# Kernel optimization log

Measured on AMD Instinct MI355X. Metric: run time of the kernel, lower is better.

## Reference

```python
import math
import jax
import jax.numpy as jnp
from jax import lax
import numpy as np


D_MODEL = 1024
BATCH = 8
SEQ = 4096
DEPTH = 2

GRID_W = 64
CTX_LEN = 256
EPS = 1e-6
ROPE_BASE = 10000.0

BR_WIDTH = D_MODEL // 2
A_DK = 128
A_DV = 128
A_HEADS = BR_WIDTH // A_DK
A_WIDTH = A_HEADS * A_DV
A_CONV = 5
A_CHUNK = 64
B_HD = 64
B_Q_HEADS = BR_WIDTH // B_HD
B_KV_HEADS = B_Q_HEADS // 4
B_WIDTH = B_Q_HEADS * B_HD
WINDOW = 128
B_BLOCK = 128
C_HD = 128
C_HEADS = BR_WIDTH // C_HD
C_WIDTH = C_HEADS * C_HD
C_CHUNK = 64
N_BRANCH = 3

SPLIT_SIZES = (3 * A_WIDTH, A_WIDTH, 2 * A_HEADS, 2 * A_HEADS,
               B_Q_HEADS * B_HD, 2 * B_KV_HEADS * B_HD, B_WIDTH,
               3 * C_WIDTH, C_WIDTH, N_BRANCH * D_MODEL)
SPLIT_POINTS = tuple(int(v) for v in np.cumsum(SPLIT_SIZES)[:-1])
IN_WIDTH = int(sum(SPLIT_SIZES))


def rms_norm(x, w):
    xf = x.astype(jnp.float32)
    y = xf * lax.rsqrt(jnp.mean(xf * xf, axis=-1, keepdims=True) + EPS)
    return (y * w.astype(jnp.float32)).astype(x.dtype)


def l2_normalize(x):
    xf = x.astype(jnp.float32)
    return xf * lax.rsqrt(jnp.sum(xf * xf, axis=-1, keepdims=True) + EPS)


def to_heads(x, h):
    b, t, _ = x.shape
    return x.reshape(b, t, h, -1).transpose(0, 2, 1, 3)


def from_heads(x):
    b, h, t, d = x.shape
    return x.transpose(0, 2, 1, 3).reshape(b, t, h * d)


def flip_t(a):
    return jnp.flip(a, axis=2)


def rope_angles(pos, n_freq):
    inv = ROPE_BASE ** (-jnp.arange(n_freq, dtype=jnp.float32) / n_freq)
    return pos[:, None] * inv[None, :]


def apply_rot(x, ang):
    x1, x2 = jnp.split(x, 2, axis=-1)
    cos = jnp.cos(ang).astype(x.dtype)
    sin = jnp.sin(ang).astype(x.dtype)
    return jnp.concatenate([x1 * cos - x2 * sin, x1 * sin + x2 * cos], axis=-1)


def apply_axial(x, ang_r, ang_c):
    half = x.shape[-1] // 2
    return jnp.concatenate([apply_rot(x[..., :half], ang_r), apply_rot(x[..., half:], ang_c)], axis=-1)


def short_conv(x, w):
    k = w.shape[0]
    p = k // 2
    return lax.conv_general_dilated(x, w[:, None, :].astype(x.dtype), window_strides=(1,),
                                    padding=[(p, p)], dimension_numbers=('NWC', 'WIO', 'NWC'),
                                    feature_group_count=x.shape[-1])


def gated_delta_chunk(q, k, v, g, beta, s0):
    b, h, t, dk = q.shape
    dv = v.shape[-1]
    c = A_CHUNK
    n = t // c
    q = q.reshape(b, h, n, c, dk)
    k = k.reshape(b, h, n, c, dk)
    v = v.reshape(b, h, n, c, dv)
    g = jnp.cumsum(g.reshape(b, h, n, c), axis=-1)
    beta = beta.reshape(b, h, n, c)
    incl = jnp.tril(jnp.ones((c, c), dtype=bool))
    strict = jnp.tril(jnp.ones((c, c), dtype=bool), -1)
    decay = jnp.exp(jnp.where(incl, g[..., :, None] - g[..., None, :], -jnp.inf))
    kb = k * beta[..., None]
    lmat = jnp.where(strict, jnp.einsum('bhnid,bhnjd->bhnij', kb, k) * decay, 0.0)
    eye = jnp.eye(c, dtype=jnp.float32)
    tinv = lax.linalg.triangular_solve(lmat + eye, jnp.broadcast_to(eye, lmat.shape),
                                       left_side=True, lower=True)
    u = jnp.einsum('bhnij,bhnjd->bhnid', tinv, v * beta[..., None])
    w = jnp.einsum('bhnij,bhnjd->bhnid', tinv, kb * jnp.exp(g)[..., None])
    qk = jnp.einsum('bhnid,bhnjd->bhnij', q, k) * decay
    q_dec = q * jnp.exp(g)[..., None]
    g_last = g[..., -1]
    k_tail = k * jnp.exp(g_last[..., None] - g)[..., None]

    def step(state, inp):
        u_n, w_n, qk_n, qd_n, kt_n, gl_n = inp
        v_new = u_n - jnp.einsum('bhcd,bhde->bhce', w_n, state)
        o_n = jnp.einsum('bhcd,bhde->bhce', qd_n, state) + jnp.einsum('bhij,bhje->bhie', qk_n, v_new)
        state = state * jnp.exp(gl_n)[..., None, None] + jnp.einsum('bhcd,bhce->bhde', kt_n, v_new)
        return state, o_n

    mv = lambda a: jnp.moveaxis(a, 2, 0)
    s_fin, o = lax.scan(step, s0, (mv(u), mv(w), mv(qk), mv(q_dec), mv(k_tail), mv(g_last)))
    return jnp.moveaxis(o, 0, 2).reshape(b, h, t, dv), s_fin


def delta_prep(qkv, b_raw, a_raw, conv_w, a_log, dt_bias):
    qkv = jax.nn.silu(short_conv(qkv, conv_w))
    q, k, v = jnp.split(qkv, 3, axis=-1)
    q = l2_normalize(to_heads(q, A_HEADS)) * (A_DK ** -0.5)
    k = l2_normalize(to_heads(k, A_HEADS))
    v = to_heads(v, A_HEADS).astype(jnp.float32)
    beta = jax.nn.sigmoid(b_raw.astype(jnp.float32)).transpose(0, 2, 1)
    g = -jnp.exp(a_log.astype(jnp.float32))[None, :, None] * jax.nn.softplus(
        (a_raw.astype(jnp.float32) + dt_bias.astype(jnp.float32)).transpose(0, 2, 1))
    return q, k, v, beta, g


def bidir_delta(q, k, v, beta, g, s0_f, s0_b):
    h = A_HEADS
    o_f, s_f = gated_delta_chunk(q, k, v, g[:, :h], beta[:, :h], s0_f)
    o_b, s_b = gated_delta_chunk(flip_t(q), flip_t(k), flip_t(v), flip_t(g[:, h:]), flip_t(beta[:, h:]), s0_b)
    return o_f + flip_t(o_b), s_f, s_b


def gated_head_rmsnorm(o, z, w):
    o = o * lax.rsqrt(jnp.mean(o * o, axis=-1, keepdims=True) + EPS) * w.astype(jnp.float32)
    return (from_heads(o) * jax.nn.silu(z.astype(jnp.float32))).astype(z.dtype)


def window_attention(q, k, v, k_ctx, v_ctx, sink):
    b, t, hq, dh = q.shape
    hkv = k.shape[2]
    grp = hq // hkv
    blk = B_BLOCK
    nb = t // blk
    l = k_ctx.shape[1]
    scale = dh ** -0.5
    qb = q.reshape(b, nb, blk, hkv, grp, dh)
    pad = ((0, 0), (blk, blk), (0, 0), (0, 0))
    kp = jnp.pad(k, pad).reshape(b, nb + 2, blk, hkv, dh)
    vp = jnp.pad(v, pad).reshape(b, nb + 2, blk, hkv, dh)
    kw = jnp.concatenate([kp[:, :-2], kp[:, 1:-1], kp[:, 2:]], axis=2)
    vw = jnp.concatenate([vp[:, :-2], vp[:, 1:-1], vp[:, 2:]], axis=2)
    s_win = jnp.einsum('bnqhgd,bnkhd->bnhgqk', qb, kw).astype(jnp.float32) * scale
    s_ctx = jnp.einsum('bnqhgd,blhd->bnhgql', qb, k_ctx).astype(jnp.float32) * scale
    rel = jnp.arange(3 * blk)[None, :] - blk - jnp.arange(blk)[:, None]
    kpos = jnp.arange(nb)[:, None] * blk - blk + jnp.arange(3 * blk)[None, :]
    valid = (jnp.abs(rel) <= WINDOW)[None] & ((kpos >= 0) & (kpos < t))[:, None, :]
    s_win = jnp.where(valid[None, :, None, None], s_win, -jnp.inf)
    sink_s = jnp.broadcast_to(sink.astype(jnp.float32).reshape(1, 1, hkv, grp, 1, 1), s_win.shape[:-1] + (1,))
    p = jax.nn.softmax(jnp.concatenate([sink_s, s_ctx, s_win], axis=-1), axis=-1)
    p_ctx = p[..., 1:1 + l].astype(v.dtype)
    p_win = p[..., 1 + l:].astype(v.dtype)
    o = (jnp.einsum('bnhgql,blhd->bnqhgd', p_ctx, v_ctx)
         + jnp.einsum('bnhgqk,bnkhd->bnqhgd', p_win, vw))
    return o.reshape(b, t, hq * dh)


def context_attention(q, k, v, sink):
    b, l, hq, dh = q.shape
    hkv = k.shape[2]
    grp = hq // hkv
    qg = q.reshape(b, l, hkv, grp, dh)
    s = jnp.einsum('bqhgd,bkhd->bhgqk', qg, k).astype(jnp.float32) * (dh ** -0.5)
    sink_s = jnp.broadcast_to(sink.astype(jnp.float32).reshape(1, hkv, grp, 1, 1), s.shape[:-1] + (1,))
    p = jax.nn.softmax(jnp.concatenate([sink_s, s], axis=-1), axis=-1)[..., 1:]
    o = jnp.einsum('bhgqk,bkhd->bqhgd', p.astype(v.dtype), v)
    return o.reshape(b, l, hq * dh)


def retention_chunk(q, k, v, log_gamma, s0):
    b, h, t, dk = q.shape
    dv = v.shape[-1]
    c = C_CHUNK
    n = t // c
    q = q.reshape(b, h, n, c, dk)
    k = k.reshape(b, h, n, c, dk)
    v = v.reshape(b, h, n, c, dv)
    idx = jnp.arange(c, dtype=jnp.float32)
    lg = log_gamma.astype(jnp.float32)[:, None]
    incl = jnp.tril(jnp.ones((c, c), dtype=bool))
    dmask = jnp.exp(jnp.where(incl, (idx[:, None] - idx[None, :]) * lg[:, :, None], -jnp.inf))
    o_inner = jnp.einsum('bhnij,bhnje->bhnie',
                         jnp.einsum('bhnid,bhnjd->bhnij', q, k) * dmask[None, :, None], v)
    q_dec = q * jnp.exp((idx + 1.0) * lg)[None, :, None, :, None]
    k_dec = k * jnp.exp((c - 1.0 - idx) * lg)[None, :, None, :, None]
    chunk_dec = jnp.exp(c * lg)[None, :, :, None]

    def step(state, inp):
        qd_n, kd_n, v_n = inp
        o_n = jnp.einsum('bhcd,bhde->bhce', qd_n, state)
        state = state * chunk_dec + jnp.einsum('bhcd,bhce->bhde', kd_n, v_n)
        return state, o_n

    mv = lambda a: jnp.moveaxis(a, 2, 0)
    s_fin, o_cross = lax.scan(step, s0, (mv(q_dec), mv(k_dec), mv(v)))
    o = o_inner + jnp.moveaxis(o_cross, 0, 2)
    return o.reshape(b, h, t, dv), s_fin


def retention_prep(qkv, ang):
    q, k, v = jnp.split(qkv, 3, axis=-1)
    q = to_heads(q, C_HEADS).astype(jnp.float32)
    k = to_heads(k, C_HEADS).astype(jnp.float32) * (C_HD ** -0.5)
    v = to_heads(v, C_HEADS).astype(jnp.float32)
    if ang is not None:
        q = apply_rot(q, ang)
        k = apply_rot(k, ang)
    return q, k, v


def bidir_retention(q, k, v, log_gamma, s0_f, s0_b):
    h = C_HEADS
    o_f, s_f = retention_chunk(q, k, v, log_gamma[:h], s0_f)
    o_b, s_b = retention_chunk(flip_t(q), flip_t(k), flip_t(v), log_gamma[h:], s0_b)
    return o_f + flip_t(o_b), s_f, s_b


def retention_out(o, z, w):
    mu = jnp.mean(o, axis=-1, keepdims=True)
    var = jnp.mean(jnp.square(o - mu), axis=-1, keepdims=True)
    o = from_heads((o - mu) * lax.rsqrt(var + EPS)) * w.astype(jnp.float32)
    return (o * jax.nn.silu(z.astype(jnp.float32))).astype(z.dtype)


def merge_branches(y_a, y_b, y_c, logits, w_br, w_o):
    g_a, g_b, g_c = jnp.split(jax.nn.sigmoid(logits), 3, axis=-1)
    merged = g_a * (y_a @ w_br[0]) + g_b * (y_b @ w_br[1]) + g_c * (y_c @ w_br[2])
    return merged @ w_o

# ... rest of the reference not shown
```

## Files before the change

kernel.hip:

```cpp
#ifndef CPU_EMU
#include <hip/hip_runtime.h>
#include <hip/hip_cooperative_groups.h>
#include <cstdio>
#include <cstdint>
namespace cg = cooperative_groups;
#define DEVI __device__ __forceinline__
#define HD __host__ __device__ __forceinline__
#define CFENCE() asm volatile("" ::: "memory")
#define LAUNDER(x) asm volatile("" : "+v"(x))
#define SCHEDB() __builtin_amdgcn_sched_barrier(0)
#else
#define CFENCE() do {} while (0)
#define LAUNDER(x) do {} while (0)
#define SCHEDB() do {} while (0)
#include <cstring>
#include <cmath>
#include <cstdio>
#include <cstdint>
#include <cstddef>
#define DEVI inline
#define HD inline
#endif

#ifndef CPU_EMU
// ... 78 lines not shown
constexpr size_t WS_BQ = WS_CQKV + al1((size_t)MT * 1536 * 2);
constexpr size_t WS_PA = WS_BQ + al1((size_t)MT * 512 * 2);
constexpr size_t WS_PC = WS_PA + al1((size_t)MT * 512 * 2);
constexpr size_t WS_T = WS_PC + al1((size_t)MT * 512 * 2);
constexpr size_t WS_GC = WS_T + al1((size_t)(MT / 64) * 8 * 8192);
constexpr size_t WS_TRET = WS_GC + al1((size_t)MT * 8 * 4);
constexpr size_t WS_BKV = WS_TRET + al1((size_t)2 * SEQ * 64 * 4);
constexpr size_t WS_HALO = WS_BKV + al1((size_t)MT * 256 * 2);
constexpr size_t WS_END = WS_HALO + al1((size_t)(MT / 64) * 4 * 1536 * 2);
constexpr size_t WS_PB1 = WS_BKV;
static_assert(WS_PB1 + (size_t)2 * ML * 512 * 2 <= (size_t)512 * MiB, "layer-1 backward parks");
static_assert((size_t)2 * MT * 512 * 2 <= (size_t)ML * DM * 4, "layer-0 backward parks in d_out");
static_assert(WS_CQKV + (size_t)MT * NMG * 2 <= WS_T, "gate tile overlay");

static_assert(WS_END <= (size_t)512 * MiB, "workspace");

struct Params {
    const float *x, *c, *ctx, *c_ctx, *w_ada, *b_ada, *norm_w, *w_in, *a_conv_w, *a_log, *a_dt_bias, *a_norm_w, *b_sink, *c_decay, *c_norm_w, *w_branch, *w_out, *final_norm_w;
    float* out; unsigned char* ws;
    int ph_lo, ph_hi;
};

#ifdef CPU_EMU
inline float u2f(unsigned u) { float f; memcpy(&f, &u, 4); return f; }
inline unsigned f2u(float f) { unsigned u; memcpy(&u, &f, 4); return u; }
#else
DEVI float u2f(unsigned u) { return __uint_as_float(u); }
DEVI unsigned f2u(float f) { return __float_as_uint(f); }
#endif
DEVI float bf2f(bf16_t h) { return u2f((unsigned)h << 16); }
DEVI bf16_t f2bf(float f) { unsigned u = f2u(f); return (bf16_t)((u + 0x7fffu + ((u >> 16) & 1u)) >> 16); }
#ifndef CPU_EMU
typedef float f32x2_t __attribute__((ext_vector_type(2))); typedef __bf16 bf16x2_t __attribute__((ext_vector_type(2)));
__device__ __forceinline__ unsigned pk2(float lo, float hi) { const f32x2_t v = {lo, hi}; const bf16x2_t b = __builtin_convertvector(v, bf16x2_t); return __builtin_bit_cast(unsigned, b); }
#else
DEVI unsigned pk2(float lo, float hi) { return (unsigned)f2bf(lo) | ((unsigned)f2bf(hi) << 16); }
#endif
DEVI float lo16(unsigned w) { return u2f(w << 16); }
DEVI float hi16(unsigned w) { return u2f(w & 0xffff0000u); }
DEVI float sigmoidf_(float x) { return 1.0f / (1.0f + expf(-x)); }
DEVI float siluf_(float x) { return x / (1.0f + expf(-x)); }
DEVI float softplusf_(float x) { return x > 20.f ? x : log1pf(expf(x)); }
DEVI void unpack8(const U4& w, float* v) { v[0] = lo16(w.x); v[1] = hi16(w.x); v[2] = lo16(w.y); v[3] = hi16(w.y); v[4] = lo16(w.z); v[5] = hi16(w.z); v[6] = lo16(w.w); v[7] = hi16(w.w); }
DEVI U4 pack8(const float* v) { U4 w; w.x = pk2(v[0], v[1]); w.y = pk2(v[2], v[3]); w.z = pk2(v[4], v[5]); w.w = pk2(v[6], v[7]); return w; }

struct Ctx { int tid, bid, nblk; };
struct TI { long id, n; };
DEVI TI thread_info(const Ctx& c) {
    const int wave = c.tid >> 6, lane = c.tid & 63;
    return TI{((long)wave * c.nblk + c.bid) * 64 + lane, (long)c.nblk * 512};
}

struct Views {
    float *MOD, *WAB, *TAX, *TRET, *GC; bf16_t *W1, *WZ, *WM, *WB, *WO; float *G, *BETA, *CTX1; bf16_t *XN, *AQKV, *CQKV, *BQ, *BKV, *PA, *PC, *Y, *Z, *L, *MRG, *T, *HALO;
    bf16_t *PAb[2], *PCb[2];
};
DEVI Views make_views(unsigned char* ws, float* outbuf = nullptr) {
    Views v;
    v.MOD = (float*)(ws + WS_MOD); v.WAB = (float*)(ws + WS_WAB); v.TAX = (float*)(ws + WS_TAX); v.TRET = (float*)(ws + WS_TRET); v.GC = (float*)(ws + WS_GC); v.W1 = (bf16_t*)(ws + WS_W1); v.WZ = (bf16_t*)(ws + WS_WZ); v.WM = (bf16_t*)(ws + WS_WM); v.WB = (bf16_t*)(ws + WS_WB); v.WO = (bf16_t*)(ws + WS_WO);
    v.G = (float*)(ws + WS_G); v.BETA = (float*)(ws + WS_BETA); v.CTX1 = (float*)(ws + WS_CTX1);
    v.XN = (bf16_t*)(ws + WS_XN); v.AQKV = (bf16_t*)(ws + WS_AQKV); v.CQKV = (bf16_t*)(ws + WS_CQKV); v.BQ = (bf16_t*)(ws + WS_BQ); v.BKV = (bf16_t*)(ws + WS_BKV);
    v.PA = (bf16_t*)(ws + WS_PA); v.PC = (bf16_t*)(ws + WS_PC); v.Y = v.AQKV; v.Z = v.CQKV; v.L = v.CQKV; v.MRG = v.XN; v.T = (bf16_t*)(ws + WS_T); v.HALO = (bf16_t*)(ws + WS_HALO);
    v.PAb[0] = (bf16_t*)outbuf; v.PCb[0] = (bf16_t*)outbuf + (size_t)MT * 512; v.PAb[1] = (bf16_t*)(ws + WS_PB1); v.PCb[1] = (bf16_t*)(ws + WS_PB1) + (size_t)ML * 512;
    return v;
}

HD int map_g1(int n) { return n < 1536 ? n : (n < 2048 ? 2064 + (n - 1536) : (n < 2304 ? 2576 + (n - 2048) : 3344 + (n - 2304))); }
HD int map_z(int n) { return n < 512 ? 1536 + n : (n < 1024 ? 2832 + (n - 512) : 4880 + (n - 1024)); }

DEVI float wave_sum(float v, int lane) {
#pragma unroll
    for (int o = 32; o >= 1; o >>= 1) v += shfl_f(v, lane ^ o);
    return v;
}
template <int W> DEVI float grp_sum(float v, int lane) {
#pragma unroll
    for (int o = W / 2; o >= 1; o >>= 1) v += shfl_f(v, lane ^ o);
    return v;
}
DEVI f32x4 ldg4(const float* p) { f32x4 v; __builtin_memcpy(&v, p, 16); return v; }
DEVI void stg4(float* p, const f32x4& v) { __builtin_memcpy(p, &v, 16); }

DEVI void prep_tile(const Ctx& cx, LQ unsigned char* lds, const float* src, int ld, int srccol0, int k0, bf16_t* dst, int K, int n0) {
    LQ float* tl = (LQ float*)lds; const int tid = cx.tid;
    { const int r = tid >> 4, c4 = (tid & 15) * 4;
#pragma unroll
      for (int rr = 0; rr < 64; rr += 32) { const f32x4 w = ldg4(src + (size_t)(k0 + r + rr) * ld + srccol0 + c4);
#pragma unroll
          for (int e = 0; e < 4; ++e) tl[(r + rr) * 65 + c4 + e] = w[e]; } }
    SYNC();
    { const int n = tid >> 3, kc = (tid & 7) * 8; float a[8];
#pragma unroll
      for (int e = 0; e < 8; ++e) a[e] = tl[(kc + e) * 65 + n];
      *(U4*)(dst + (size_t)(n0 + n) * K + k0 + kc) = pack8(a); }
    SYNC();
}
DEVI void phase_prep_w(const Ctx& cx, const Params& p, LQ unsigned char* lds, int l) {
    const Views v = make_views(p.ws);
    constexpr int T1 = (N1 / 64) * 16, TZ = (NZ / 64) * 16, TM = (NMG / 64) * 16, TB = 3 * 16 * 8, TO = 16 * 16, TL = T1 + TZ + TM + TB + TO;
    for (int t = cx.bid; t < TL; t += cx.nblk) {
        int r = t;
        const float* win = p.w_in + (size_t)l * DM * INW;
        if (r < T1) { const int nt = r / 16, kt = r % 16; prep_tile(cx, lds, win, INW, map_g1(nt * 64), kt * 64, v.W1, DM, nt * 64); continue; } r -= T1;
        if (r < TZ) { const int nt = r / 16, kt = r % 16; prep_tile(cx, lds, win, INW, map_z(nt * 64), kt * 64, v.WZ, DM, nt * 64); continue; } r -= TZ;
        if (r < TM) { const int nt = r / 16, kt = r % 16; prep_tile(cx, lds, win, INW, 5392 + nt * 64, kt * 64, v.WM, DM, nt * 64); continue; } r -= TM;
        if (r < TB) { const int br = r / 128, r2 = r % 128, nt = r2 / 8, kt = r2 % 8; prep_tile(cx, lds, p.w_branch + ((size_t)l * 3 + br) * 512 * DM, DM, nt * 64, kt * 64, v.WB + (size_t)br * DM * 512, 512, nt * 64); continue; } r -= TB;
        { const int nt = r / 16, kt = r % 16; prep_tile(cx, lds, p.w_out + (size_t)l * DM * DM, DM, nt * 64, kt * 64, v.WO, DM, nt * 64); }
    }
}
DEVI void phase_prep(const Ctx& cx, const Params& p, LQ unsigned char* lds) {
    const Views v = make_views(p.ws); const TI ti = thread_info(cx);
    phase_prep_w(cx, p, lds, 0);
    long tb = ti.id; LAUNDER(tb);
    for (long i = tb; i < (long)NLAYER * 16 * DM; i += ti.n) { const int l = (int)(i / (16 * DM)), j = (int)((i / DM) % 16), k = (int)(i % DM); v.WAB[i] = p.w_in[((size_t)l * DM + k) * INW + 2048 + j]; }
    LAUNDER(tb);
    for (long i = tb; i < 64 * 16; i += ti.n) { const int pos = (int)(i >> 4), f = (int)(i & 15); const float ang = (float)pos * powf(10000.0f, -(float)f / 16.0f); v.TAX[i] = cosf(ang); v.TAX[1024 + i] = sinf(ang); }
    LAUNDER(tb);
    for (long i = tb; i < (long)SEQ * 64; i += ti.n) { const int pos = (int)(i >> 6), f = (int)(i & 63); const float ang = (float)pos * powf(10000.0f, -(float)f / 64.0f); v.TRET[i] = cosf(ang); v.TRET[(size_t)SEQ * 64 + i] = sinf(ang); }
    const long nmod = (long)NLAYER * (NB + 1) * 3072;
    LAUNDER(tb);
    for (long i = tb; i < nmod; i += ti.n) {
        const int l = (int)(i / ((NB + 1) * 3072)), rem = (int)(i % ((NB + 1) * 3072)), b = rem / 3072, n = rem % 3072;
        const float* cv = b < NB ? p.c + (size_t)b * DM : p.c_ctx;
        const float* w = p.w_ada + (size_t)l * DM * 3072 + n;
        float acc = 0.f;
#pragma unroll 8
        for (int k = 0; k < DM; ++k) { const float cvk = cv[k]; acc += (cvk / (1.0f + FEXP(-cvk))) * w[(size_t)k * 3072]; }
        v.MOD[i] = acc + p.b_ada[l * 3072 + n];
    }
}

DEVI const float* xrow_in(const Params& p, const Views& v, int layer, int m) {
    if (layer == 0) return m < ML ? p.x + (size_t)m * DM : p.ctx + (size_t)(m - ML) * DM;
    return m < ML ? p.out + (size_t)m * DM : v.CTX1 + (size_t)(m - ML) * DM;
}
DEVI void phase_norm(const Ctx& cx, const Params& p, int layer) {
    const Views v = make_views(p.ws);
    const int wave = RFL(cx.tid >> 6), lane = cx.tid & 63;
    const float* nw = p.norm_w + layer * DM; const float* wab = v.WAB + (size_t)layer * 16 * DM;
    for (int qd = wave * cx.nblk + cx.bid; qd < MT / 4; qd += 8 * cx.nblk) {
        f32x4 xv[4][4];
#pragma unroll
        for (int r = 0; r < 4; ++r) { const int m = 4 * qd + r; const float* xr = xrow_in(p, v, layer, m); float ss = 0.f;
#pragma unroll
            for (int j = 0; j < 4; ++j) { xv[r][j] = ldg4(xr + 256 * j + 4 * lane); ss += xv[r][j][0] * xv[r][j][0] + xv[r][j][1] * xv[r][j][1] + xv[r][j][2] * xv[r][j][2] + xv[r][j][3] * xv[r][j][3]; }
            ss = wave_sum(ss, lane);
            const float rr = 1.0f / sqrtf(ss * (1.0f / DM) + EPSF);
            const int b = m < ML ? m / SEQ : NB; const float* mod = v.MOD + ((size_t)layer * (NB + 1) + b) * 3072;
#pragma unroll
            for (int j = 0; j < 4; ++j) { const int k0 = 256 * j + 4 * lane; const f32x4 n4 = ldg4(nw + k0), s4 = ldg4(mod + 1024 + k0), h4 = ldg4(mod + k0);
#pragma unroll
                for (int e = 0; e < 4; ++e) xv[r][j][e] = xv[r][j][e] * rr * n4[e] * (1.0f + s4[e]) + h4[e];
                unsigned long long w = (unsigned long long)pk2(xv[r][j][0], xv[r][j][1]) | ((unsigned long long)pk2(xv[r][j][2], xv[r][j][3]) << 32);
                *(unsigned long long*)(v.XN + (size_t)m * DM + k0) = w; } }
        float mine[4] = {0.f, 0.f, 0.f, 0.f};
#pragma unroll 2
        for (int jj = 0; jj < 16; ++jj) { float a[4] = {0.f, 0.f, 0.f, 0.f};
#pragma unroll
            for (int j = 0; j < 4; ++j) { const f32x4 w4 = ldg4(wab + jj * DM + 256 * j + 4 * lane);
#pragma unroll
                for (int r = 0; r < 4; ++r) a[r] += xv[r][j][0] * w4[0] + xv[r][j][1] * w4[1] + xv[r][j][2] * w4[2] + xv[r][j][3] * w4[3]; }
#pragma unroll
            for (int r = 0; r < 4; ++r) { a[r] = wave_sum(a[r], lane); if (lane == jj) mine[r] = a[r]; } }
#pragma unroll
        for (int r = 0; r < 4; ++r) { const size_t m = (size_t)4 * qd + r;
            if (lane < 8) v.BETA[m * 8 + lane] = sigmoidf_(mine[r]);
            else if (lane < 16) v.G[m * 8 + lane - 8] = -expf(p.a_log[layer * 8 + lane - 8]) * softplusf_(mine[r] + p.a_dt_bias[layer * 8 + lane - 8]); }
    }
}

template <int PRB = 0> DEVI void phase_conv(const Ctx& cx, const Params& p, int layer) {
    const Views v = make_views(p.ws); const TI ti = thread_info(cx);
    const float* cw = p.a_conv_w + (size_t)layer * 5 * 1536;
    for (long it = ti.id; it < (long)(MT / 64) * 1536; it += ti.n) {
        const int gch = (int)(it / 1536), c = (int)(it % 1536);
        const bool lat = gch < ML / 64; const int ci = lat ? gch % NCH_L : (gch - ML / 64) % NCH_C; const bool first = ci == 0, last = ci == (lat ? NCH_L : NCH_C) - 1;
        bf16_t* col = v.AQKV + (size_t)gch * 64 * 1536 + c;
        const float w0 = cw[c], w1 = cw[1536 + c], w2 = cw[2 * 1536 + c], w3 = cw[3 * 1536 + c], w4 = cw[4 * 1536 + c];
        float xv[68];
        xv[0] = first ? 0.f : bf2f(v.HALO[((size_t)(gch - 1) * 4 + 2) * 1536 + c]); xv[1] = first ? 0.f : bf2f(v.HALO[((size_t)(gch - 1) * 4 + 3) * 1536 + c]);
        xv[66] = last ? 0.f : bf2f(v.HALO[((size_t)(gch + 1) * 4 + 0) * 1536 + c]); xv[67] = last ? 0.f : bf2f(v.HALO[((size_t)(gch + 1) * 4 + 1) * 1536 + c]);
#pragma unroll
        for (int t = 0; t < 64; ++t) xv[2 + t] = bf2f(col[(size_t)t * 1536]);
#pragma unroll
        for (int t = 0; t < 64; ++t) { const float y = w0 * xv[t] + w1 * xv[t + 1] + w2 * xv[t + 2] + w3 * xv[t + 3] + w4 * xv[t + 4];
            if (PRB) v.PA[((size_t)gch * 64 + t) * 512 + (c & 511)] = f2bf(y / (1.0f + FEXP(-y))); else col[(size_t)t * 1536] = f2bf(y / (1.0f + FEXP(-y))); }
    }
}

DEVI void phase_prep2(const Ctx& cx, const Params& p, int layer) {
    const Views v = make_views(p.ws);
    const int wave = RFL(cx.tid >> 6), lane = cx.tid & 63;
    for (int m = wave * cx.nblk + cx.bid; m < MT; m += 8 * cx.nblk) {
        {
            bf16_t* ptr = v.AQKV + (size_t)m * 1536 + 16 * lane; float f[16]; unpack8(*(const U4*)ptr, f); unpack8(*(const U4*)(ptr + 8), f + 8);
            float ss = 0.f;
#pragma unroll
            for (int e = 0; e < 16; ++e) ss += f[e] * f[e];
            ss = grp_sum<8>(ss, lane);
            const float sc = (1.0f / sqrtf(ss + EPSF)) * (lane < 32 ? 0.08838834764831845f : 1.0f);
#pragma unroll
            for (int e = 0; e < 16; ++e) f[e] *= sc;
            *(U4*)ptr = pack8(f); *(U4*)(ptr + 8) = pack8(f + 8);
        }
        if (m < ML && lane < 40) {
            const int t = m % SEQ, hh = lane >> 2, pu = lane & 3, half = pu >> 1, ch = pu & 1; const int pos = half == 0 ? t / GRIDW : t % GRIDW;
            bf16_t* ptr = (hh < 8 ? v.BQ + (size_t)m * 512 + hh * 64 : v.BKV + (size_t)m * 256 + (hh - 8) * 64) + half * 32 + ch * 8;
            float x1[8], x2[8]; unpack8(*(const U4*)ptr, x1); unpack8(*(const U4*)(ptr + 16), x2);
            const float* cs = v.TAX + pos * 16 + ch * 8; const float* sn = cs + 1024;
#pragma unroll
            for (int e = 0; e < 8; ++e) { const float a = x1[e], bb = x2[e]; x1[e] = a * cs[e] - bb * sn[e]; x2[e] = a * sn[e] + bb * cs[e]; }
            *(U4*)ptr = pack8(x1); *(U4*)(ptr + 16) = pack8(x2);
        }
        {
            const int which = lane >> 5, h = (lane >> 3) & 3, pu = lane & 7;
            bf16_t* ptr = v.CQKV + (size_t)m * 1536 + which * 512 + h * 128 + pu * 8;
            const float sc = which == 1 ? 0.08838834764831845f : 1.0f;
            if (m < ML) {
                float x1[8], x2[8]; unpack8(*(const U4*)ptr, x1); unpack8(*(const U4*)(ptr + 64), x2);
                const float* cs = v.TRET + (size_t)(m % SEQ) * 64 + pu * 8; const float* sn = cs + (size_t)SEQ * 64;
#pragma unroll
                for (int e = 0; e < 8; ++e) { const float a = x1[e] * sc, bb = x2[e] * sc; x1[e] = a * cs[e] - bb * sn[e]; x2[e] = a * sn[e] + bb * cs[e]; }
                *(U4*)ptr = pack8(x1); *(U4*)(ptr + 64) = pack8(x2);
            } else if (which == 1) {
                float x1[8], x2[8]; unpack8(*(const U4*)ptr, x1); unpack8(*(const U4*)(ptr + 64), x2);
#pragma unroll
                for (int e = 0; e < 8; ++e) { x1[e] *= sc; x2[e] *= sc; }
                *(U4*)ptr = pack8(x1); *(U4*)(ptr + 64) = pack8(x2);
            }
        }
    }
}

DEVI void phase_y(const Ctx& cx, const Params& p, int layer) {
    const Views v = make_views(p.ws, p.out);
    const int wave = RFL(cx.tid >> 6), lane = cx.tid & 63;
    const int mrows = layer == 0 ? MT : ML;
    for (int m = wave * cx.nblk + cx.bid; m < mrows; m += 8 * cx.nblk) {
        const int c0 = 8 * lane; float o[8], z[8], y[8];
        {   unpack8(*(const U4*)(v.PA + (size_t)m * 512 + c0), o); unpack8(*(const U4*)(v.PAb[layer] + (size_t)m * 512 + c0), z);
#pragma unroll
            for (int e = 0; e < 8; ++e) o[e] += z[e];
            unpack8(*(const U4*)(v.Z + (size_t)m * 1536 + c0), z);
            float ss = 0.f;
#pragma unroll
            for (int e = 0; e < 8; ++e) ss += o[e] * o[e];
            ss = grp_sum<16>(ss, lane); const float rs = 1.0f / sqrtf(ss * (1.0f / 128.0f) + EPSF);
            const float* w = p.a_norm_w + layer * 128 + (c0 & 127);
#pragma unroll
            for (int e = 0; e < 8; ++e) y[e] = o[e] * rs * w[e] * (z[e] / (1.0f + FEXP(-z[e])));
            *(U4*)(v.Y + (size_t)m * 512 + c0) = pack8(y); }
        {   unpack8(*(const U4*)(v.BQ + (size_t)m * 512 + c0), o); unpack8(*(const U4*)(v.Z + (size_t)m * 1536 + 512 + c0), z);
#pragma unroll
            for (int e = 0; e < 8; ++e) y[e] = o[e] * (z[e] / (1.0f + FEXP(-z[e])));
            *(U4*)(v.Y + ((size_t)MT + m) * 512 + c0) = pack8(y); }
        {   unpack8(*(const U4*)(v.PC + (size_t)m * 512 + c0), o); unpack8(*(const U4*)(v.PCb[layer] + (size_t)m * 512 + c0), z);
#pragma unroll
            for (int e = 0; e < 8; ++e) o[e] += z[e];
            unpack8(*(const U4*)(v.Z + (size_t)m * 1536 + 1024 + c0), z);
            float sm = 0.f;
#pragma unroll
            for (int e = 0; e < 8; ++e) sm += o[e];
            const float mu = grp_sum<16>(sm, lane) * (1.0f / 128.0f); float qv = 0.f;
#pragma unroll
            for (int e = 0; e < 8; ++e) { o[e] -= mu; qv += o[e] * o[e]; }
            const float rs = 1.0f / sqrtf(grp_sum<16>(qv, lane) * (1.0f / 128.0f) + EPSF);
            const float* w = p.c_norm_w + layer * 512 + c0;
#pragma unroll
            for (int e = 0; e < 8; ++e) y[e] = o[e] * rs * w[e] * (z[e] / (1.0f + FEXP(-z[e])));
// ... 187 lines not shown
                    SCHEDB();
                    o[i] = Gm * aQ;
                    if (MIX == 0) R[i] = Vt + a4 * aK; else vn[i] = Vt;
                }
                if (MIX == 0) {
                    bf16x8 Rb[2]; Rb[0] = packb(R[0], R[1]); Rb[1] = packb(R[2], R[3]);
                    bf16x8 tf[6];
                    tf[0] = ld8l(B + SC_TB + arow * 144 + (8 * q) * 2); tf[1] = ld8l(B + SC_TB + (4 + arow) * 144 + (8 * q) * 2);
                    tf[2] = ld8l(B + SC_TB + (32 + arow) * 144 + (8 * q) * 2); tf[3] = ld8l(B + SC_TB + (32 + arow) * 144 + (32 + 8 * q) * 2);
                    tf[4] = ld8l(B + SC_TB + (36 + arow) * 144 + (8 * q) * 2); tf[5] = ld8l(B + SC_TB + (36 + arow) * 144 + (32 + 8 * q) * 2);
                    const f32x4 z4 = {0.f, 0.f, 0.f, 0.f};
                    SCHEDB();
                    vn[0] = MFMA16(tf[0], Rb[0], z4); vn[1] = MFMA16(tf[1], Rb[0], z4);
                    vn[2] = MFMA16(tf[3], Rb[1], MFMA16(tf[2], Rb[0], z4)); vn[3] = MFMA16(tf[5], Rb[1], MFMA16(tf[4], Rb[0], z4));
                }
            }
            {
                bf16x8 vnb[2], veb[2];
                vnb[0] = packb(vn[0], vn[1]); vnb[1] = packb(vn[2], vn[3]);
                { f32x4 ve[4];
#pragma unroll
                  for (int i = 0; i < 4; ++i) ve[i] = ld4fl(B + SC_SC + (128 + 32 * (i >> 1) + 8 * q + 4 * (i & 1)) * 4) * vn[i];
                  veb[0] = packb(ve[0], ve[1]); veb[1] = packb(ve[2], ve[3]); }
                { bf16x8 pf[6];
                  pf[0] = ld8l(B + SC_PB + arow * 144 + (8 * q) * 2); pf[1] = ld8l(B + SC_PB + (4 + arow) * 144 + (8 * q) * 2);
                  pf[2] = ld8l(B + SC_PB + (32 + arow) * 144 + (8 * q) * 2); pf[3] = ld8l(B + SC_PB + (32 + arow) * 144 + (32 + 8 * q) * 2);
                  pf[4] = ld8l(B + SC_PB + (36 + arow) * 144 + (8 * q) * 2); pf[5] = ld8l(B + SC_PB + (36 + arow) * 144 + (32 + 8 * q) * 2);
                  SCHEDB();
                  o[0] = MFMA16(pf[0], vnb[0], o[0]); o[1] = MFMA16(pf[1], vnb[0], o[1]);
                  o[2] = MFMA16(pf[3], vnb[1], MFMA16(pf[2], vnb[0], o[2])); o[3] = MFMA16(pf[5], vnb[1], MFMA16(pf[4], vnb[0], o[3])); }
                const float g63 = sc[64 + 63];
#pragma unroll
                for (int tp = 0; tp < 8; tp += 4) {
                    s16x4 lo[4][2], hi[4][2];
#pragma unroll
                    for (int t = 0; t < 4; ++t)
#pragma unroll
                        for (int s2 = 0; s2 < 2; ++s2) { const int colb = (32 * ((tp + t) >> 1) + 8 * (c & 3) + 4 * ((tp + t) & 1)) * 2;
                            lo[t][s2] = trread(B + SC_KB + (32 * s2 + 8 * q + (c >> 2)) * 272 + colb);
                            hi[t][s2] = trread(B + SC_KB + (32 * s2 + 8 * q + 4 + (c >> 2)) * 272 + colb); }
                    SCHEDB();
#pragma unroll
                    for (int t = 0; t < 4; ++t) { f32x4 acc = St[tp + t] * g63;
#pragma unroll
                        for (int s2 = 0; s2 < 2; ++s2) { bf16x8 kt; kt[0] = lo[t][s2][0]; kt[1] = lo[t][s2][1]; kt[2] = lo[t][s2][2]; kt[3] = lo[t][s2][3]; kt[4] = hi[t][s2][0]; kt[5] = hi[t][s2][1]; kt[6] = hi[t][s2][2]; kt[7] = hi[t][s2][3];
                            acc = MFMA16(kt, veb[s2], acc); }
                        St[tp + t] = acc; }
                }
                const size_t m0 = (size_t)chain_row0(b, DIR, n);
                if (!(DIR == 1 && layer == NLAYER - 1 && n < NCH_C))
#pragma unroll
                for (int i = 0; i < 4; ++i)
#pragma unroll
                    for (int r = 0; r < 4; ++r) { const int row = 32 * (i >> 1) + 8 * q + 4 * (i & 1) + r; const size_t m = m0 + (row ^ rx);
                        bf16_t* pp = PARK + m * 512 + h * 128 + 64 * half + 16 * wave + c;
                        if (!(PF & 2)) *pp = f2bf(o[i][r]); else if (o[i][r] == 12345.678f) *pp = 0; }
            }
            LSYNC();
        }
    }
}
template <int PF = 0> DEVI void phase_scan(const Ctx& cx, const Params& p, LQ unsigned char* lds, int layer) {
    const Views v = make_views(p.ws, p.out);
    const int nitem = 2 * NB * 4 * 2;
    for (int item = cx.bid; item < nitem; item += cx.nblk) scan_chain<0, PF>(cx, p, v, lds, layer, item / (8 * NB), (item >> 3) % NB, (item >> 1) & 3, item & 1);
    CFENCE();
    for (int item = (cx.bid + cx.nblk - (nitem % cx.nblk)) % cx.nblk; item < nitem; item += cx.nblk) scan_chain<1, PF>(cx, p, v, lds, layer, item / (8 * NB), (item >> 3) % NB, (item >> 1) & 3, item & 1);
}

constexpr int AT_V = 9216, AT_BUF = 18432;
template <bool CTXQ, int PRB = 0> DEVI void attn_unit(const Ctx& cx, const Params& p, const Views& v, LQ unsigned char* lds, int layer, int b, int hkv, int blk) {
    const int tid = cx.tid, wave = RFL(tid >> 6), lane = tid & 63, q = lane >> 4, c = lane & 15;
    const int g = wave >> 1, rh = wave & 1, hq = 4 * hkv + g;
    const size_t mq0 = (CTXQ ? (size_t)ML + (size_t)b * CTXL : (size_t)b * SEQ) + 64 * blk + 32 * rh;
    bf16x8 qf[2][2];
#pragma unroll
    for (int i = 0; i < 2; ++i)
#pragma unroll
        for (int s2 = 0; s2 < 2; ++s2) qf[i][s2] = ld8g(v.BQ + (mq0 + 16 * i + c) * 512 + hq * 64 + 32 * s2 + 8 * q);
    const int wlo = CTXQ ? 0 : (2 - blk > 0 ? 2 - blk : 0), whi = CTXQ ? 0 : (NCH_L + 2 - blk < 5 ? NCH_L + 2 - blk : 5);
    const int ntile = NCH_C + (whi - wlo);
    const int lrow = tid >> 3, lpc = tid & 7;
    auto tile_row0 = [&](int j, int& tstart) -> size_t { if (j < NCH_C) { tstart = -100000; return (size_t)ML + (size_t)b * CTXL + 64 * j; } tstart = 64 * (blk - 2 + wlo + (j - NCH_C)); return (size_t)b * SEQ + tstart; };
    U4 kreg, vreg;
    auto tload = [&](int j) { int ts; const size_t r0 = tile_row0(j, ts); const bf16_t* src = v.BKV + (r0 + lrow) * 256 + hkv * 64 + lpc * 8; kreg = *(const U4*)src; vreg = *(const U4*)(src + 128); };
    auto twrite = [&](int bufi) { LQ unsigned char* B = lds + bufi * AT_BUF; st16l(B + lrow * 144 + lpc * 16, kreg); st16l(B + AT_V + lrow * 144 + lpc * 16, vreg); };
    float mrun[2], lrun[2]; f32x4 ot[4][2];
    mrun[0] = mrun[1] = p.b_sink[layer * 8 + hq]; lrun[0] = lrun[1] = 1.0f;
#pragma unroll
    for (int dt = 0; dt < 4; ++dt) { ot[dt][0] = (f32x4){0.f, 0.f, 0.f, 0.f}; ot[dt][1] = (f32x4){0.f, 0.f, 0.f, 0.f}; }
    SYNC();
    tload(0); twrite(0);
    SYNC();
    for (int j = 0; j < ntile; ++j) {
        LQ unsigned char* B = lds + (j & 1) * AT_BUF;
        if (j + 1 < ntile) tload(j + 1);
        int tstart; (void)tile_row0(j, tstart);
        f32x4 st[4][2];
#pragma unroll
        for (int kt = 0; kt < 4; ++kt) {
            const bf16x8 k0 = ld8l(B + (16 * kt + c) * 144 + (8 * q) * 2), k1 = ld8l(B + (16 * kt + c) * 144 + (32 + 8 * q) * 2);
#pragma unroll
            for (int i = 0; i < 2; ++i) { f32x4 acc = {0.f, 0.f, 0.f, 0.f}; acc = MFMA16(k0, qf[i][0], acc); acc = MFMA16(k1, qf[i][1], acc); st[kt][i] = acc * 0.125f; }
        }
        if (j >= NCH_C) {
#pragma unroll
            for (int i = 0; i < 2; ++i) { const int tq = 64 * blk + 32 * rh + 16 * i + c;
#pragma unroll
                for (int kt = 0; kt < 4; ++kt)
#pragma unroll
                    for (int r = 0; r < 4; ++r) { const int d = tstart + 16 * kt + 4 * q + r - tq; if (d > 128 || d < -128) st[kt][i][r] = -INFINITY; } }
        }
        bf16x8 pb[2][2];
#pragma unroll
        for (int i = 0; i < 2; ++i) {
            float mx = st[0][i][0];
#pragma unroll
            for (int kt = 0; kt < 4; ++kt)
#pragma unroll
                for (int r = 0; r < 4; ++r) mx = fmaxf(mx, st[kt][i][r]);
            mx = fmaxf(mx, shfl_f(mx, lane ^ 16)); mx = fmaxf(mx, shfl_f(mx, lane ^ 32));
            const float mnew = fmaxf(mrun[i], mx), alpha = FEXP(mrun[i] - mnew);
            float ls = 0.f;
#pragma unroll
            for (int kt = 0; kt < 4; ++kt)
#pragma unroll
                for (int r = 0; r < 4; ++r) { const float e = FEXP(st[kt][i][r] - mnew); st[kt][i][r] = e; ls += e; }
            ls += shfl_f(ls, lane ^ 16); ls += shfl_f(ls, lane ^ 32);
            lrun[i] = lrun[i] * alpha + ls; mrun[i] = mnew;
#pragma unroll
            for (int dt = 0; dt < 4; ++dt) ot[dt][i] = ot[dt][i] * alpha;
            pb[i][0] = packb(st[0][i], st[1][i]); pb[i][1] = packb(st[2][i], st[3][i]);
        }
#pragma unroll
        for (int dt = 0; dt < 4; ++dt)
#pragma unroll
            for (int ks = 0; ks < 2; ++ks) {
                const s16x4 lo = trread(B + AT_V + (32 * ks + 4 * q + (c >> 2)) * 144 + (16 * dt + 4 * (c & 3)) * 2);
                const s16x4 hi = trread(B + AT_V + (32 * ks + 16 + 4 * q + (c >> 2)) * 144 + (16 * dt + 4 * (c & 3)) * 2);
                bf16x8 vt; vt[0] = lo[0]; vt[1] = lo[1]; vt[2] = lo[2]; vt[3] = lo[3]; vt[4] = hi[0]; vt[5] = hi[1]; vt[6] = hi[2]; vt[7] = hi[3];
                ot[dt][0] = MFMA16(vt, pb[0][ks], ot[dt][0]); ot[dt][1] = MFMA16(vt, pb[1][ks], ot[dt][1]);
            }
        if (j + 1 < ntile) twrite((j + 1) & 1);
        SYNC();
    }
#pragma unroll
    for (int i = 0; i < 2; ++i) { const float il = 1.0f / lrun[i];
#pragma unroll
        for (int dt = 0; dt < 4; ++dt) { const f32x4 o4 = ot[dt][i] * il;
            unsigned long long w = (unsigned long long)pk2(o4[0], o4[1]) | ((unsigned long long)pk2(o4[2], o4[3]) << 32);
            *(unsigned long long*)((PRB ? v.PA : v.BQ) + (mq0 + 16 * i + c) * 512 + hq * 64 + 16 * dt + 4 * q) = w; } }
}
template <int PRB = 0> DEVI void phase_attn(const Ctx& cx, const Params& p, LQ unsigned char* lds, int layer) {
    const Views v = make_views(p.ws);
    const int nlat = NB * 2 * NCH_L, nctx = layer == 0 ? NB * 2 * NCH_C : 0;
    for (int item = cx.bid; item < nlat + nctx; item += cx.nblk) {
        if (item < nlat) attn_unit<false, PRB>(cx, p, v, lds, layer, item / (2 * NCH_L), (item / NCH_L) & 1, item % NCH_L);
        else { const int it = item - nlat; attn_unit<true, PRB>(cx, p, v, lds, layer, it / (2 * NCH_C), (it / NCH_C) & 1, it % NCH_C); }
    }
}

struct StG1 { bf16_t *AQKV, *BQ, *BKV, *CQKV, *HALO;
    DEVI void st8(int row, int col, const float* a) const {
        bf16_t* dst = col < 1536 ? AQKV + (size_t)row * 1536 + col : (col < 2048 ? BQ + (size_t)row * 512 + (col - 1536) : (col < 2304 ? BKV + (size_t)row * 256 + (col - 2048) : CQKV + (size_t)row * 1536 + (col - 2304)));
        const U4 w = pack8(a); *(U4*)dst = w;
        const int r64 = row & 63;
        if (col < 1536 && (r64 < 2 || r64 >= 62)) *(U4*)(HALO + ((size_t)(row >> 6) * 4 + (r64 < 2 ? r64 : r64 - 60)) * 1536 + col) = w; } };
struct StPlain { bf16_t* O; int ld;
    DEVI void st8(int row, int col, const float* a) const { *(U4*)(O + (size_t)row * ld + col) = pack8(a); } };
struct StMerge { const bf16_t* L; bf16_t* MRG; int br;
    DEVI void st8(int row, int col, const float* a) const {
        float lg[8], o[8]; unpack8(*(const U4*)(L + (size_t)row * NMG + br * 1024 + col), lg);
        if (br) unpack8(*(const U4*)(MRG + (size_t)row * DM + col), o); else { for (int e = 0; e < 8; ++e) o[e] = 0.f; }
        for (int e = 0; e < 8; ++e) o[e] += sigmoidf_(lg[e]) * a[e];
        *(U4*)(MRG + (size_t)row * DM + col) = pack8(o); }
    static constexpr bool HAS_LD = true;
    DEVI void ld8(int row, int col, U4& x0, U4& x1) const { x0 = *(const U4*)(L + (size_t)row * NMG + br * 1024 + col); if (br) x1 = *(const U4*)(MRG + (size_t)row * DM + col); else x1 = U4{0u, 0u, 0u, 0u}; }
    DEVI void fin8(int row, int col, const float* a, const U4& x0, const U4& x1) const {
        float lg[8], o[8]; unpack8(x0, lg); unpack8(x1, o);
        for (int e = 0; e < 8; ++e) o[e] += a[e] / (1.0f + FEXP(-lg[e]));
        *(U4*)(MRG + (size_t)row * DM + col) = pack8(o); } };
struct StMerge3 { const bf16_t* L; bf16_t* MRG;
    DEVI void st8(int row, int col, const float* a) const { const int br = col >> 10; StMerge{L, MRG, br}.st8(row - br * MT, col & 1023, a); }
    DEVI void ld8(int row, int col, U4& x0, U4& x1) const { const int br = col >> 10, r = row - br * MT, c = col & 1023; x0 = *(const U4*)(L + (size_t)r * NMG + br * 1024 + c); if (br) x1 = *(const U4*)(MRG + (size_t)r * DM + c); else x1 = U4{0u, 0u, 0u, 0u}; }
    DEVI void fin8(int row, int col, const float* a, const U4& x0, const U4& x1) const { const int br = col >> 10; StMerge{L, MRG, br}.fin8(row - br * MT, col & 1023, a, x0, x1); } };
struct StResid { const float *xlat, *xctx; float *olat, *octx; const float* mod;
    DEVI void st4(int row, int col, const float* a) const {
        const float* xi = row < ML ? xlat + (size_t)row * DM + col : xctx + (size_t)(row - ML) * DM + col;
        float* xo = row < ML ? olat + (size_t)row * DM + col : octx + (size_t)(row - ML) * DM + col;
        const int b = row < ML ? row / SEQ : NB; const float* g = mod + (size_t)b * 3072 + 2048 + col;
        for (int e = 0; e < 4; ++e) xo[e] = xi[e] + g[e] * a[e]; }
    DEVI f32x4 ldx(int row, int col) const { return ldg4(row < ML ? xlat + (size_t)row * DM + col : xctx + (size_t)(row - ML) * DM + col); }
    DEVI f32x4 ldgate(int row, int col) const { const int b = row < ML ? row / SEQ : NB; return ldg4(mod + (size_t)b * 3072 + 2048 + col); }
    DEVI void fin4(int row, int col, const f32x4& acc, const f32x4& x, const f32x4& g) const { stg4(row < ML ? olat + (size_t)row * DM + col : octx + (size_t)(row - ML) * DM + col, x + g * acc); } };

#ifndef CPU_EMU
namespace pg8 {
#define PG8_LAS __attribute__((address_space(3)))
typedef short bf16x8 __attribute__((ext_vector_type(8)));
typedef float f32x4 __attribute__((ext_vector_type(4)));
constexpr int BM = 256, BK = 64, HALF = 128, HTB = HALF * BK * 2, STAGE_BYTES = 8 * HTB, NXCD = 8, WGM = 8;
__host__ __device__ __forceinline__ int lds_byte(int r, int c) { const int st = (r >> 4) * 2 + (c >> 5), rr = r & 15, cc = c & 31, ob = rr * 64 + cc * 2; return st * 1024 + (ob ^ (((ob >> 9) & 1) << 5)); }
__host__ __device__ __forceinline__ void stage_rc(int b, int& R, int& C) { const int st = b / 1024, sb = b % 1024, swz = sb ^ (((sb >> 9) & 1) << 5); R = (st >> 1) * 16 + swz / 64; C = (st & 1) * 32 + (swz % 64) / 2; }
__host__ __device__ __forceinline__ int perm32(int rho) { const int n = rho >> 4, i = rho & 15; return 8 * (i >> 2) + 4 * n + (i & 3); }
struct Unit { int pm, pn; };
struct Gemm { const bf16_t* A; const bf16_t* Bt; int M, N, K; };
struct StaticOrder {
    int nM, nN, nwg, G, c;
    __host__ __device__ void init(int M, int N, int G_, int c_) { nM = M / BM; nN = N / BM; nwg = nM * nN; G = G_; c = c_; }
    __host__ __device__ bool next(int i, Unit& u) const {
        const long L = (long)i * G + c; if (L >= nwg) return false;
        int wgid = (int)L; { const int q = nwg / NXCD, r = nwg % NXCD, xcd = wgid % NXCD, off = wgid / NXCD; wgid = (xcd < r ? xcd * (q + 1) : r * (q + 1) + (xcd - r) * q) + off; }
        const int nig = WGM * nN, gid = wgid / nig, fm = gid * WGM, gsz = (nM - fm) < WGM ? (nM - fm) : WGM;
        u.pm = fm + ((wgid % nig) % gsz); u.pn = (wgid % nig) / gsz; return true;
    }
    __device__ __forceinline__ void a_ready(const Unit&) const {}
    __device__ __forceinline__ void done(const Unit&) const {}
};
struct BranchOrder {
    StaticOrder so;
    __host__ __device__ void init(int M, int G_, int c_) { so.init(M, 1024, G_, c_); }
    __host__ __device__ bool next(int i, Unit& u) const { Unit t; if (!so.next(i / 3, t)) return false; const int br = i % 3; u.pm = br * (MT / 256) + t.pm; u.pn = br * 4 + t.pn; return true; }
    __device__ __forceinline__ void a_ready(const Unit&) const {}
    __device__ __forceinline__ void done(const Unit&) const {}
};
template <class F> struct Epi8 {
    static constexpr bool PERM = true, AFTER_DRAIN = false; F f;
    __device__ __forceinline__ void operator()(const f32x4 (&acc)[2][2][4][2], const Unit& u, int wr, int wc, int fr, int fq) const {
// ... 453 lines not shown
```

Baseline: 3.486 ms.

## Rework weight prep, adaLN modulation, conv pairing, and attention KV prefetch

Weight transposition tiles are now done per wave, each wave with its own LDS slice and wave-level sync, so a block handles eight tiles in parallel instead of one. The adaLN modulation GEMV splits K across lanes and reduces with shuffles, which lets more threads share each output and gives coalesced loads. The short conv now handles two channels per thread with packed bf16 loads and stores. The window-attention KV loader prefetches two tiles ahead with alternating register sets. Together these raise register and LDS use and may lower occupancy.

Measured after the change: 3.370 ms. 1.03x faster.

```diff
diff --git a/kernel.hip b/kernel.hip
--- a/kernel.hip
+++ b/kernel.hip
@@ -184,23 +184,28 @@
 DEVI void stg4(float* p, const f32x4& v) { __builtin_memcpy(p, &v, 16); }
 
 DEVI void prep_tile(const Ctx& cx, LQ unsigned char* lds, const float* src, int ld, int srccol0, int k0, bf16_t* dst, int K, int n0) {
-    LQ float* tl = (LQ float*)lds; const int tid = cx.tid;
-    { const int r = tid >> 4, c4 = (tid & 15) * 4;
-#pragma unroll
-      for (int rr = 0; rr < 64; rr += 32) { const f32x4 w = ldg4(src + (size_t)(k0 + r + rr) * ld + srccol0 + c4);
-#pragma unroll
-          for (int e = 0; e < 4; ++e) tl[(r + rr) * 65 + c4 + e] = w[e]; } }
-    SYNC();
-    { const int n = tid >> 3, kc = (tid & 7) * 8; float a[8];
-#pragma unroll
-      for (int e = 0; e < 8; ++e) a[e] = tl[(kc + e) * 65 + n];
-      *(U4*)(dst + (size_t)(n0 + n) * K + k0 + kc) = pack8(a); }
-    SYNC();
+    const int wave = RFL(cx.tid >> 6), lane = cx.tid & 63;
+    LQ float* tl = (LQ float*)(lds + wave * 16640);
+    { const int r = lane >> 4, c4 = (lane & 15) * 4; f32x4 w[16];
+#pragma unroll
+      for (int i = 0; i < 16; ++i) w[i] = ldg4(src + (size_t)(k0 + r + 4 * i) * ld + srccol0 + c4);
+#pragma unroll
+      for (int i = 0; i < 16; ++i)
+#pragma unroll
+          for (int e = 0; e < 4; ++e) tl[(r + 4 * i) * 65 + c4 + e] = w[i][e]; }
+    WSYNC();
+    { const int kc = (lane & 7) * 8;
+#pragma unroll
+      for (int i = 0; i < 8; ++i) { const int n = (lane >> 3) + 8 * i; float a[8];
+#pragma unroll
+          for (int e = 0; e < 8; ++e) a[e] = tl[(kc + e) * 65 + n];
+          *(U4*)(dst + (size_t)(n0 + n) * K + k0 + kc) = pack8(a); } }
+    WSYNC();
 }
 DEVI void phase_prep_w(const Ctx& cx, const Params& p, LQ unsigned char* lds, int l) {
     const Views v = make_views(p.ws);
     constexpr int T1 = (N1 / 64) * 16, TZ = (NZ / 64) * 16, TM = (NMG / 64) * 16, TB = 3 * 16 * 8, TO = 16 * 16, TL = T1 + TZ + TM + TB + TO;
-    for (int t = cx.bid; t < TL; t += cx.nblk) {
+    for (int t = RFL(cx.tid >> 6) * cx.nblk + cx.bid; t < TL; t += 8 * cx.nblk) {
         int r = t;
         const float* win = p.w_in + (size_t)l * DM * INW;
         if (r < T1) { const int nt = r / 16, kt = r % 16; prep_tile(cx, lds, win, INW, map_g1(nt * 64), kt * 64, v.W1, DM, nt * 64); continue; } r -= T1;
@@ -219,16 +224,18 @@
     for (long i = tb; i < 64 * 16; i += ti.n) { const int pos = (int)(i >> 4), f = (int)(i & 15); const float ang = (float)pos * powf(10000.0f, -(float)f / 16.0f); v.TAX[i] = cosf(ang); v.TAX[1024 + i] = sinf(ang); }
     LAUNDER(tb);
     for (long i = tb; i < (long)SEQ * 64; i += ti.n) { const int pos = (int)(i >> 6), f = (int)(i & 63); const float ang = (float)pos * powf(10000.0f, -(float)f / 64.0f); v.TRET[i] = cosf(ang); v.TRET[(size_t)SEQ * 64 + i] = sinf(ang); }
-    const long nmod = (long)NLAYER * (NB + 1) * 3072;
-    LAUNDER(tb);
-    for (long i = tb; i < nmod; i += ti.n) {
-        const int l = (int)(i / ((NB + 1) * 3072)), rem = (int)(i % ((NB + 1) * 3072)), b = rem / 3072, n = rem % 3072;
-        const float* cv = b < NB ? p.c + (size_t)b * DM : p.c_ctx;
-        const float* w = p.w_ada + (size_t)l * DM * 3072 + n;
-        float acc = 0.f;
+    {
+        const int wave = RFL(cx.tid >> 6), lane = cx.tid & 63, nl = lane & 7, ks = lane >> 3;
+        for (int it = wave * cx.nblk + cx.bid; it < NLAYER * (NB + 1) * 384; it += 8 * cx.nblk) {
+            const int l = it / ((NB + 1) * 384), rem = it % ((NB + 1) * 384), b = rem / 384, n = (rem % 384) * 8 + nl;
+            const float* cv = (b < NB ? p.c + (size_t)b * DM : p.c_ctx) + ks * 128;
+            const float* w = p.w_ada + (size_t)l * DM * 3072 + (size_t)ks * 128 * 3072 + n;
+            float acc = 0.f;
 #pragma unroll 8
-        for (int k = 0; k < DM; ++k) { const float cvk = cv[k]; acc += (cvk / (1.0f + FEXP(-cvk))) * w[(size_t)k * 3072]; }
-        v.MOD[i] = acc + p.b_ada[l * 3072 + n];
+            for (int k = 0; k < 128; ++k) { const float cvk = cv[k]; acc += (cvk / (1.0f + FEXP(-cvk))) * w[(size_t)k * 3072]; }
+            acc += shfl_f(acc, lane ^ 8); acc += shfl_f(acc, lane ^ 16); acc += shfl_f(acc, lane ^ 32);
+            if (ks == 0) v.MOD[((size_t)l * (NB + 1) + b) * 3072 + n] = acc + p.b_ada[l * 3072 + n];
+        }
     }
 }
 
@@ -274,19 +281,24 @@
 template <int PRB = 0> DEVI void phase_conv(const Ctx& cx, const Params& p, int layer) {
     const Views v = make_views(p.ws); const TI ti = thread_info(cx);
     const float* cw = p.a_conv_w + (size_t)layer * 5 * 1536;
-    for (long it = ti.id; it < (long)(MT / 64) * 1536; it += ti.n) {
-        const int gch = (int)(it / 1536), c = (int)(it % 1536);
+    for (long it = ti.id; it < (long)(MT / 64) * 768; it += ti.n) {
+        const int gch = (int)(it / 768), c = 2 * (int)(it % 768);
         const bool lat = gch < ML / 64; const int ci = lat ? gch % NCH_L : (gch - ML / 64) % NCH_C; const bool first = ci == 0, last = ci == (lat ? NCH_L : NCH_C) - 1;
         bf16_t* col = v.AQKV + (size_t)gch * 64 * 1536 + c;
-        const float w0 = cw[c], w1 = cw[1536 + c], w2 = cw[2 * 1536 + c], w3 = cw[3 * 1536 + c], w4 = cw[4 * 1536 + c];
-        float xv[68];
-        xv[0] = first ? 0.f : bf2f(v.HALO[((size_t)(gch - 1) * 4 + 2) * 1536 + c]); xv[1] = first ? 0.f : bf2f(v.HALO[((size_t)(gch - 1) * 4 + 3) * 1536 + c]);
-        xv[66] = last ? 0.f : bf2f(v.HALO[((size_t)(gch + 1) * 4 + 0) * 1536 + c]); xv[67] = last ? 0.f : bf2f(v.HALO[((size_t)(gch + 1) * 4 + 1) * 1536 + c]);
-#pragma unroll
-        for (int t = 0; t < 64; ++t) xv[2 + t] = bf2f(col[(size_t)t * 1536]);
-#pragma unroll
-        for (int t = 0; t < 64; ++t) { const float y = w0 * xv[t] + w1 * xv[t + 1] + w2 * xv[t + 2] + w3 * xv[t + 3] + w4 * xv[t + 4];
-            if (PRB) v.PA[((size_t)gch * 64 + t) * 512 + (c & 511)] = f2bf(y / (1.0f + FEXP(-y))); else col[(size_t)t * 1536] = f2bf(y / (1.0f + FEXP(-y))); }
+        float wa[5], wb[5];
+#pragma unroll
+        for (int j = 0; j < 5; ++j) { wa[j] = cw[j * 1536 + c]; wb[j] = cw[j * 1536 + c + 1]; }
+        unsigned xw[68];
+        xw[0] = first ? 0u : *(const unsigned*)(v.HALO + ((size_t)(gch - 1) * 4 + 2) * 1536 + c); xw[1] = first ? 0u : *(const unsigned*)(v.HALO + ((size_t)(gch - 1) * 4 + 3) * 1536 + c);
+        xw[66] = last ? 0u : *(const unsigned*)(v.HALO + ((size_t)(gch + 1) * 4 + 0) * 1536 + c); xw[67] = last ? 0u : *(const unsigned*)(v.HALO + ((size_t)(gch + 1) * 4 + 1) * 1536 + c);
+#pragma unroll
+        for (int t = 0; t < 64; ++t) xw[2 + t] = *(const unsigned*)(col + (size_t)t * 1536);
+#pragma unroll
+        for (int t = 0; t < 64; ++t) {
+            float ya = 0.f, yb = 0.f;
+#pragma unroll
+            for (int j = 0; j < 5; ++j) { ya += wa[j] * lo16(xw[t + j]); yb += wb[j] * hi16(xw[t + j]); }
+            *(unsigned*)(col + (size_t)t * 1536) = pk2(ya / (1.0f + FEXP(-ya)), yb / (1.0f + FEXP(-yb))); }
     }
 }
 
@@ -640,19 +652,19 @@
     const int ntile = NCH_C + (whi - wlo);
     const int lrow = tid >> 3, lpc = tid & 7;
     auto tile_row0 = [&](int j, int& tstart) -> size_t { if (j < NCH_C) { tstart = -100000; return (size_t)ML + (size_t)b * CTXL + 64 * j; } tstart = 64 * (blk - 2 + wlo + (j - NCH_C)); return (size_t)b * SEQ + tstart; };
-    U4 kreg, vreg;
-    auto tload = [&](int j) { int ts; const size_t r0 = tile_row0(j, ts); const bf16_t* src = v.BKV + (r0 + lrow) * 256 + hkv * 64 + lpc * 8; kreg = *(const U4*)src; vreg = *(const U4*)(src + 128); };
-    auto twrite = [&](int bufi) { LQ unsigned char* B = lds + bufi * AT_BUF; st16l(B + lrow * 144 + lpc * 16, kreg); st16l(B + AT_V + lrow * 144 + lpc * 16, vreg); };
+    U4 kr0, vr0, kr1, vr1;
+    auto tload = [&](int j, U4& kr, U4& vr) { int ts; const size_t r0 = tile_row0(j, ts); const bf16_t* src = v.BKV + (r0 + lrow) * 256 + hkv * 64 + lpc * 8; kr = *(const U4*)src; vr = *(const U4*)(src + 128); };
+    auto twrite = [&](int bufi, const U4& kr, const U4& vr) { LQ unsigned char* B = lds + bufi * AT_BUF; st16l(B + lrow * 144 + lpc * 16, kr); st16l(B + AT_V + lrow * 144 + lpc * 16, vr); };
     float mrun[2], lrun[2]; f32x4 ot[4][2];
     mrun[0] = mrun[1] = p.b_sink[layer * 8 + hq]; lrun[0] = lrun[1] = 1.0f;
 #pragma unroll
     for (int dt = 0; dt < 4; ++dt) { ot[dt][0] = (f32x4){0.f, 0.f, 0.f, 0.f}; ot[dt][1] = (f32x4){0.f, 0.f, 0.f, 0.f}; }
     SYNC();
-    tload(0); twrite(0);
+    tload(0, kr0, vr0); twrite(0, kr0, vr0); if (ntile > 1) tload(1, kr1, vr1);
     SYNC();
-    for (int j = 0; j < ntile; ++j) {
+    auto tile_step = [&](int j, U4& kl, U4& vl, const U4& kw, const U4& vw) {
         LQ unsigned char* B = lds + (j & 1) * AT_BUF;
-        if (j + 1 < ntile) tload(j + 1);
+        if (j + 2 < ntile) tload(j + 2, kl, vl);
         int tstart; (void)tile_row0(j, tstart);
         f32x4 st[4][2];
 #pragma unroll
@@ -699,9 +711,10 @@
                 bf16x8 vt; vt[0] = lo[0]; vt[1] = lo[1]; vt[2] = lo[2]; vt[3] = lo[3]; vt[4] = hi[0]; vt[5] = hi[1]; vt[6] = hi[2]; vt[7] = hi[3];
                 ot[dt][0] = MFMA16(vt, pb[0][ks], ot[dt][0]); ot[dt][1] = MFMA16(vt, pb[1][ks], ot[dt][1]);
             }
-        if (j + 1 < ntile) twrite((j + 1) & 1);
+        if (j + 1 < ntile) twrite((j + 1) & 1, kw, vw);
         SYNC();
-    }
+    };
+    for (int j = 0; j < ntile; j += 2) { tile_step(j, kr0, vr0, kr1, vr1); if (j + 1 < ntile) tile_step(j + 1, kr1, vr1, kr0, vr0); }
 #pragma unroll
     for (int i = 0; i < 2; ++i) { const float il = 1.0f / lrun[i];
 #pragma unroll
```
